# Optimization experiments

Hardware: AMD Instinct MI355X
Metric: run time of the kernel (lower is better)

## Reference

```python
import jax, jax.numpy as jnp
from jax import lax

D_MODEL = 1024
BATCH = 2
SEQ = 8192
DEPTH = 2
DEC_BATCH = 8
DEC_SEQ = 2048

N_META = 16
MIX_WIDTH = D_MODEL
ATT_HEADS = 8
QK_NOPE = 64
QK_ROPE = 32
V_HEAD = 64
Q_LORA = 256
KV_LORA = 128
ATT_WIDTH = ATT_HEADS * V_HEAD
RWKV_HEAD = 64
RWKV_WIDTH = MIX_WIDTH - ATT_WIDTH
RWKV_HEADS = RWKV_WIDTH // RWKV_HEAD
DECAY_LORA = 64
ICLR_LORA = 64
GATE_LORA = 160
N_DIR = 2
D_FF = 2816
Q_BLOCK = 128
ROPE_THETA = 10000.0
RMS_EPS = 1e-6
LNX_EPS = 64e-5
MLA_COLS = Q_LORA + KV_LORA + QK_ROPE
RWKV_COLS = 3 * RWKV_WIDTH + N_DIR * DECAY_LORA + N_DIR * ICLR_LORA + GATE_LORA
IN_COLS = MLA_COLS + RWKV_COLS


def rmsnorm(x, g):
    xf = x.astype(jnp.float32)
    y = xf * lax.rsqrt(jnp.mean(xf * xf, axis=-1, keepdims=True) + RMS_EPS)
    return (y * g.astype(jnp.float32)).astype(x.dtype)


def swiglu(x, w_gate, w_up, w_down):
    return (jax.nn.silu(x @ w_gate) * (x @ w_up)) @ w_down


def rope_tables(length, dim):
    inv = 1.0 / (ROPE_THETA ** (jnp.arange(0, dim, 2, dtype=jnp.float32) / dim))
    ang = jnp.arange(length, dtype=jnp.float32)[:, None] * inv[None, :]
    return jnp.cos(ang), jnp.sin(ang)


def apply_rope(x, cos, sin):
    half = x.shape[-1] // 2
    x1 = x[..., :half].astype(jnp.float32)
    x2 = x[..., half:].astype(jnp.float32)
    return jnp.concatenate([x1 * cos - x2 * sin, x2 * cos + x1 * sin], axis=-1).astype(x.dtype)


def mla_attention(p_mla, q_norm, w_uq, kv_norm, w_ukv):
    b, l, _ = p_mla.shape
    c_q = rmsnorm(p_mla[..., :Q_LORA], q_norm)
    c_kv = rmsnorm(p_mla[..., Q_LORA:Q_LORA + KV_LORA], kv_norm)
    q = (c_q @ w_uq).reshape(b, l, ATT_HEADS, QK_NOPE + QK_ROPE)
    kv = (c_kv @ w_ukv).reshape(b, l, ATT_HEADS, QK_NOPE + V_HEAD)
    cos, sin = rope_tables(l, QK_ROPE)
    q_nope = q[..., :QK_NOPE]
    q_rope = apply_rope(q[..., QK_NOPE:], cos[:, None, :], sin[:, None, :])
    k_rope = apply_rope(p_mla[..., Q_LORA + KV_LORA:], cos, sin)
    k_nope = kv[..., :QK_NOPE]
    v = kv[..., QK_NOPE:]
    scale = (QK_NOPE + QK_ROPE) ** -0.5
    n_blk = -(-l // Q_BLOCK)
    pad = n_blk * Q_BLOCK - l

    def blocks(t):
        t = jnp.pad(t, ((0, 0), (0, pad), (0, 0), (0, 0)))
        return jnp.moveaxis(t.reshape(b, n_blk, Q_BLOCK, ATT_HEADS, t.shape[-1]), 1, 0)

    def attend(qb):
        qn, qr = qb
        s = jnp.einsum('bqhd,bkhd->bhqk', qn, k_nope) + jnp.einsum('bqhr,bkr->bhqk', qr, k_rope)
        pr = jax.nn.softmax(s.astype(jnp.float32) * scale, axis=-1)
        return jnp.einsum('bhqk,bkhd->bqhd', pr.astype(v.dtype), v)

    o = lax.map(attend, (blocks(q_nope), blocks(q_rope)))
    return jnp.moveaxis(o, 0, 1).reshape(b, n_blk * Q_BLOCK, ATT_WIDTH)[:, :l]


def token_shift_centred(p, mu):
    prev = jnp.pad(p, ((0, 0), (1, 0), (0, 0)))[:, :-1]
    nxt = jnp.pad(p, ((0, 0), (0, 1), (0, 0)))[:, 1:]
    return p + mu[0] * (prev - p) + mu[1] * (nxt - p)


def to_scan(t):
    t = jnp.moveaxis(t.astype(jnp.float32), 1, 0)
    t = jnp.stack([t[:, :, 0], t[::-1, :, 1]], axis=1)
    return t.reshape(t.shape[0], N_DIR, t.shape[2], RWKV_HEADS, RWKV_HEAD)


def rwkv7_scan(r, w, k, v, aa, bb):
    b = r.shape[2]
    s0 = jnp.zeros((N_DIR, b, RWKV_HEADS, RWKV_HEAD, RWKV_HEAD), jnp.float32)

    def step(S, inp):
        rt, wt, kt, vt, at, bt = inp
        sa = jnp.einsum('dbhvk,dbhk->dbhv', S, at)
        S = S * wt[..., None, :] + sa[..., :, None] * bt[..., None, :] + vt[..., :, None] * kt[..., None, :]
        return S, jnp.einsum('dbhvk,dbhk->dbhv', S, rt)

    _, ys = lax.scan(step, s0, (r, w, k, v, aa, bb))
    return ys


def rwkv7_bidir(p_rwkv, shift_mu, decay_w0, decay_w2, iclr_a0, iclr_a2, gate_g2,
                key_k_k, key_k_a, bonus_r_k, lnx_w, lnx_b):
    b, l, _ = p_rwkv.shape
    C = RWKV_WIDTH
    p = token_shift_centred(p_rwkv, shift_mu)
    o1 = 3 * C
    o2 = o1 + N_DIR * DECAY_LORA
    o3 = o2 + N_DIR * ICLR_LORA
    r = p[..., :C]
    k = p[..., C:2 * C]
    v = p[..., 2 * C:o1]
    dw = p[..., o1:o2].reshape(b, l, N_DIR, DECAY_LORA)
    da = p[..., o2:o3].reshape(b, l, N_DIR, ICLR_LORA)
    dg = p[..., o3:]
    wl = (decay_w0 + jnp.einsum('bldr,drc->bldc', jnp.tanh(dw), decay_w2)).astype(jnp.float32)
    wl = -jax.nn.softplus(-wl) - 0.5
    decay = jnp.exp(-jnp.exp(wl))
    a = jax.nn.sigmoid((iclr_a0 + jnp.einsum('bldr,drc->bldc', da, iclr_a2)).astype(jnp.float32))
    g = jax.nn.sigmoid(dg) @ gate_g2
    kk = (k * key_k_k).astype(jnp.float32).reshape(b, l, RWKV_HEADS, RWKV_HEAD)
    kk = (kk / jnp.maximum(jnp.linalg.norm(kk, axis=-1, keepdims=True), 1e-12)).reshape(b, l, C)
    k_dir = k.astype(jnp.float32)[:, :, None, :] * (1.0 + (a - 1.0) * key_k_a.astype(jnp.float32))
    both = lambda t: jnp.broadcast_to(t[:, :, None, :], (b, l, N_DIR, C))
    ys = rwkv7_scan(to_scan(both(r)), to_scan(decay), to_scan(k_dir), to_scan(both(v)),
                    to_scan(both(-kk)), to_scan(kk[:, :, None, :] * a))
    y = jnp.moveaxis(ys[:, 0] + ys[::-1, 1], 0, 1)
    mu = jnp.mean(y, axis=-1, keepdims=True)
    var = jnp.mean(jnp.square(y - mu), axis=-1, keepdims=True)
    yn = ((y - mu) * lax.rsqrt(var + LNX_EPS)).reshape(b, l, C) * lnx_w + lnx_b
    rh = r.astype(jnp.float32).reshape(b, l, RWKV_HEADS, RWKV_HEAD)
    kh = jnp.sum(k_dir, axis=2).reshape(b, l, RWKV_HEADS, RWKV_HEAD)
    vh = v.astype(jnp.float32).reshape(b, l, RWKV_HEADS, RWKV_HEAD)
    bonus = (jnp.sum(rh * kh * bonus_r_k, axis=-1, keepdims=True) * vh).reshape(b, l, C)
    return ((yn + bonus) * g.astype(jnp.float32)).astype(p_rwkv.dtype)


def encode(x, meta_tokens, ffn1_norm, ffn1_w_gate, ffn1_w_up, ffn1_w_down, mix_norm, w_in, shift_mu,
           q_norm, w_uq, kv_norm, w_ukv, decay_w0, decay_w2, iclr_a0, iclr_a2, gate_g2, key_k_k,
           key_k_a, bonus_r_k, lnx_w, lnx_b, w_out, ffn2_norm, ffn2_w_gate, ffn2_w_up, ffn2_w_down,
           final_norm):
    b = x.shape[0]
    meta = jnp.broadcast_to(meta_tokens.astype(x.dtype)[None], (b, N_META, D_MODEL))
    h = jnp.concatenate([meta, x], axis=1)
    for i in range(DEPTH):
        h = h + 0.5 * swiglu(rmsnorm(h, ffn1_norm[i]), ffn1_w_gate[i], ffn1_w_up[i], ffn1_w_down[i])
        proj = rmsnorm(h, mix_norm[i]) @ w_in[i]
        att = mla_attention(proj[..., :MLA_COLS], q_norm[i], w_uq[i], kv_norm[i], w_ukv[i])
        rw = rwkv7_bidir(proj[..., MLA_COLS:], shift_mu[i], decay_w0[i], decay_w2[i], iclr_a0[i],
                         iclr_a2[i], gate_g2[i], key_k_k[i], key_k_a[i], bonus_r_k[i], lnx_w[i], lnx_b[i])
        h = h + jnp.concatenate([att, rw], axis=-1) @ w_out[i]
        h = h + 0.5 * swiglu(rmsnorm(h, ffn2_norm[i]), ffn2_w_gate[i], ffn2_w_up[i], ffn2_w_down[i])
    return rmsnorm(h, final_norm)[:, N_META:]


def setup_inputs(seed: int = 0) -> dict:
    key = jax.random.key(seed)
    ks = jax.random.split(key, 40)
    f32 = jnp.float32
    nrm = lambda k, shape, fan_in: jax.random.normal(k, shape, f32) * fan_in ** -0.5
    gain = lambda k, shape: 1.0 + 0.02 * jax.random.normal(k, shape, f32)
    L = DEPTH
    C = RWKV_WIDTH
    return {
        'x_prompt': jax.random.normal(ks[0], (BATCH, SEQ, D_MODEL), f32),
        'x_sample': jax.random.normal(ks[1], (DEC_BATCH, DEC_SEQ, D_MODEL), f32),
        'meta_tokens': jax.random.normal(ks[2], (N_META, D_MODEL), f32),
        'ffn1_norm': gain(ks[3], (L, D_MODEL)),
        'ffn1_w_gate': nrm(ks[4], (L, D_MODEL, D_FF), D_MODEL),
        'ffn1_w_up': nrm(ks[5], (L, D_MODEL, D_FF), D_MODEL),
        'ffn1_w_down': nrm(ks[6], (L, D_FF, D_MODEL), D_FF),
        'mix_norm': gain(ks[7], (L, D_MODEL)),
        'w_in': nrm(ks[8], (L, D_MODEL, IN_COLS), D_MODEL),
        'shift_mu': jax.random.uniform(ks[9], (L, 2, RWKV_COLS), f32, 0.0, 0.5),
        'q_norm': gain(ks[10], (L, Q_LORA)),
        'w_uq': nrm(ks[11], (L, Q_LORA, ATT_HEADS * (QK_NOPE + QK_ROPE)), Q_LORA),
        'kv_norm': gain(ks[12], (L, KV_LORA)),
        'w_ukv': nrm(ks[13], (L, KV_LORA, ATT_HEADS * (QK_NOPE + V_HEAD)), KV_LORA),
        'decay_w0': jax.random.uniform(ks[14], (L, N_DIR, C), f32, -6.0, 1.0),
        'decay_w2': nrm(ks[15], (L, N_DIR, DECAY_LORA, C), DECAY_LORA),
        'iclr_a0': 0.1 * jax.random.normal(ks[16], (L, N_DIR, C), f32),
        'iclr_a2': nrm(ks[17], (L, N_DIR, ICLR_LORA, C), ICLR_LORA),
        'gate_g2': nrm(ks[18], (L, GATE_LORA, C), GATE_LORA),
        'key_k_k': 0.85 + 0.02 * jax.random.normal(ks[19], (L, C), f32),
        'key_k_a': gain(ks[20], (L, C)),
        'bonus_r_k': 0.1 * jax.random.normal(ks[21], (L, RWKV_HEADS, RWKV_HEAD), f32),
        'lnx_w': gain(ks[22], (L, C)),
        'lnx_b': 0.02 * jax.random.normal(ks[23], (L, C), f32),
        'w_out': nrm(ks[24], (L, MIX_WIDTH, D_MODEL), MIX_WIDTH),
        'ffn2_norm': gain(ks[25], (L, D_MODEL)),
        'ffn2_w_gate': nrm(ks[26], (L, D_MODEL, D_FF), D_MODEL),
        'ffn2_w_up': nrm(ks[27], (L, D_MODEL, D_FF), D_MODEL),
        'ffn2_w_down': nrm(ks[28], (L, D_FF, D_MODEL), D_FF),
        'final_norm': gain(ks[29], (D_MODEL,)),
    }


def reference(x_prompt, x_sample, meta_tokens, ffn1_norm, ffn1_w_gate, ffn1_w_up, ffn1_w_down, mix_norm,
              w_in, shift_mu, q_norm, w_uq, kv_norm, w_ukv, decay_w0, decay_w2, iclr_a0, iclr_a2, gate_g2,
              key_k_k, key_k_a, bonus_r_k, lnx_w, lnx_b, w_out, ffn2_norm, ffn2_w_gate, ffn2_w_up,
              ffn2_w_down, final_norm):
    weights = (meta_tokens, ffn1_norm, ffn1_w_gate, ffn1_w_up, ffn1_w_down, mix_norm, w_in, shift_mu,
               q_norm, w_uq, kv_norm, w_ukv, decay_w0, decay_w2, iclr_a0, iclr_a2, gate_g2, key_k_k,
               key_k_a, bonus_r_k, lnx_w, lnx_b, w_out, ffn2_norm, ffn2_w_gate, ffn2_w_up, ffn2_w_down,
               final_norm)
    y_prompt = encode(x_prompt, *weights)
    y_sample = encode(x_sample, *weights)
    return (y_prompt, y_sample)
```

## Files before the change

kernel.hip:

```cpp
#include <hip/hip_runtime.h>
#include <hip/hip_cooperative_groups.h>
#include <cstdio>
namespace cg = cooperative_groups;

typedef unsigned short u16;
typedef __attribute__((ext_vector_type(8))) short bf16x8;
typedef __attribute__((ext_vector_type(16))) float f32x16;
#define DI __device__ __forceinline__
#define MFMA(a, b, c) __builtin_amdgcn_mfma_f32_32x32x16_bf16((a), (b), (c), 0, 0, 0)

constexpr int T = 32928, TP = 33024, LPR = 8208, LSM = 2064, NMT = 129;
constexpr int NTHR = 512;
constexpr float RMS_EPS = 1e-6f, LNX_EPS = 64e-5f;
constexpr float QSCALE = 0.10206207261596575f * 1.4426950408889634f;
constexpr int OFF_IN = 0, OFF_UQ = 2621440, OFF_UKV = 2818048, OFF_DEC = 2949120, OFF_A = 3014656, OFF_G = 3080192, OFF_OUT = 3178496, WM_ELEMS = 4227072;
constexpr int OFF_WD = 5767168, WF_ELEMS = 8650752;
constexpr int SMEM_BYTES = 149504;

__constant__ double ROPE_INV[16] = {1.0, 0.5623413251903491, 0.31622776601683794, 0.1778279410038923, 0.1, 0.05623413251903491,
  0.031622776601683794, 0.01778279410038923, 0.01, 0.005623413251903491, 0.0031622776601683794, 0.001778279410038923,
  0.001, 0.0005623413251903491, 0.00031622776601683794, 0.0001778279410038923};

struct Params {
  const float *x_prompt, *x_sample, *meta, *ffn1_norm, *ffn1_wg, *ffn1_wu, *ffn1_wd, *mix_norm, *w_in, *shift_mu, *q_norm, *w_uq,
// ... 29 lines not shown
  x += __int_as_float(__builtin_amdgcn_update_dpp(0, __float_as_int(x), 0x141, 0xf, 0xf, false));
  return x;
}
DI float sum16(float x) {
  x += __int_as_float(__builtin_amdgcn_update_dpp(0, __float_as_int(x), 0x128, 0xf, 0xf, false));
  x += __int_as_float(__builtin_amdgcn_update_dpp(0, __float_as_int(x), 0x124, 0xf, 0xf, false));
  x += __int_as_float(__builtin_amdgcn_update_dpp(0, __float_as_int(x), 0x122, 0xf, 0xf, false));
  x += __int_as_float(__builtin_amdgcn_update_dpp(0, __float_as_int(x), 0x121, 0xf, 0xf, false));
  return x;
}
DI float rstd16(const float* ssq, int m) {
  float s = 0.f;
#pragma unroll
  for (int c = 0; c < 16; ++c) s += ssq[(size_t)c * TP + m];
  return rsqrtf(s * (1.f / 1024.f) + RMS_EPS);
}

struct CJob { const float* src; const float* gain; u16* dst; int K, N, ld, map, nkt; };
DI int rowmap(int map, int n) {
  if (map == 1) return (n >> 5) * 64 + (n & 31);
  if (map == 2) return (n >> 5) * 64 + 32 + (n & 31);
  if (map == 3) return n < 416 ? n : n + 96;
  return n;
}
DI void conv_tile(const CJob& jb, int t, char* smem) {
  float* tile = (float*)smem;
  const int tid = tidx();
  const int kt = t % jb.nkt, ntile = t / jb.nkt;
  const int k0 = kt * 64, n0 = ntile * 64;
  const int tx = tid & 63, ty = tid >> 6;
#pragma unroll
  for (int i = 0; i < 8; ++i) {
    int k = k0 + ty + 8 * i;
    float v = 0.f;
    if (k < jb.K) { v = jb.src[(size_t)k * jb.N + n0 + tx]; if (jb.gain) v *= jb.gain[k]; }
    tile[(ty + 8 * i) * 65 + tx] = v;
  }
  __syncthreads();
  const int ny = tid >> 3, kx = tid & 7;
  uint4 o;
  o.x = pack2(tile[(kx * 8 + 0) * 65 + ny], tile[(kx * 8 + 1) * 65 + ny]);
  o.y = pack2(tile[(kx * 8 + 2) * 65 + ny], tile[(kx * 8 + 3) * 65 + ny]);
  o.z = pack2(tile[(kx * 8 + 4) * 65 + ny], tile[(kx * 8 + 5) * 65 + ny]);
  o.w = pack2(tile[(kx * 8 + 6) * 65 + ny], tile[(kx * 8 + 7) * 65 + ny]);
  *(uint4*)(jb.dst + (size_t)rowmap(jb.map, n0 + ny) * jb.ld + k0 + kx * 8) = o;
  __syncthreads();
}
constexpr int NCONV_FFN = 2112, NCONV_MIX = 1032;
DI void conv_ffn(CP p, int l, int f, int t, char* smem) {
  CJob jb;
  u16* slot = (l == 1 && f == 0) ? p.kn : p.wF;
  const float* wg = f ? p.ffn2_wg : p.ffn1_wg; const float* wu = f ? p.ffn2_wu : p.ffn1_wu; const float* wd = f ? p.ffn2_wd : p.ffn1_wd;
  const float* nr = f ? p.ffn2_norm : p.ffn1_norm;
  if (t < 704) { jb = CJob{wg + (size_t)l * 1024 * 2816, nr + l * 1024, slot, 1024, 2816, 1024, 1, 16}; }
  else if (t < 1408) { t -= 704; jb = CJob{wu + (size_t)l * 1024 * 2816, nr + l * 1024, slot, 1024, 2816, 1024, 2, 16}; }
  else { t -= 1408; jb = CJob{wd + (size_t)l * 2816 * 1024, nullptr, slot + OFF_WD, 2816, 1024, 2816, 0, 44}; }
  conv_tile(jb, t, smem);
}
DI void conv_mix(CP p, int l, int t, char* smem) {
  CJob jb;
  if (t < 592) jb = CJob{p.w_in + (size_t)l * 1024 * 2368, p.mix_norm + l * 1024, p.wM + OFF_IN, 1024, 2368, 1024, 3, 16};
  else if (t < 640) { t -= 592; jb = CJob{p.w_uq + (size_t)l * 256 * 768, p.q_norm + l * 256, p.wM + OFF_UQ, 256, 768, 256, 0, 4}; }
  else if (t < 672) { t -= 640; jb = CJob{p.w_ukv + (size_t)l * 128 * 1024, p.kv_norm + l * 128, p.wM + OFF_UKV, 128, 1024, 128, 0, 2}; }
  else if (t < 688) { t -= 672; int d = t >> 3; t &= 7; jb = CJob{p.decay_w2 + (size_t)(l * 2 + d) * 64 * 512, nullptr, p.wM + OFF_DEC + d * 32768, 64, 512, 64, 0, 1}; }
  else if (t < 704) { t -= 688; int d = t >> 3; t &= 7; jb = CJob{p.iclr_a2 + (size_t)(l * 2 + d) * 64 * 512, nullptr, p.wM + OFF_A + d * 32768, 64, 512, 64, 0, 1}; }
  else if (t < 728) { t -= 704; jb = CJob{p.gate_g2 + (size_t)l * 160 * 512, nullptr, p.wM + OFF_G, 160, 512, 192, 0, 3}; }
  else if (t < 984) { t -= 728; jb = CJob{p.w_out + (size_t)l * 1024 * 1024, nullptr, p.wM + OFF_OUT, 1024, 1024, 1024, 0, 16}; }
  else {
    t -= 984;
    size_t base = (t < 24) ? (size_t)416 * 1024 + (size_t)t * 4096 : (size_t)2464 * 1024 + (size_t)(t - 24) * 4096;
    *(uint4*)(p.wM + OFF_IN + base + tidx() * 8) = make_uint4(0, 0, 0, 0);
    return;
  }
  conv_tile(jb, t, smem);
}

struct GArgs { const u16 *a0, *a1; int ld0, ld1, split, ks0; const u16* W; int K; int layer; float scale; };
enum { EPI_UP = 0, EPI_RES = 1, EPI_INPROJ = 2, EPI_Q = 3, EPI_KV = 4, EPI_POST = 5 };

DI uint4 load_gate(CP p, int layer, int m, int k) {
  uint4 z = make_uint4(0, 0, 0, 0);
  if (m >= T || k >= 160) return z;
  int s, pos, L; row2seq(m, s, pos, L);
  const u16* pb = p.regB + (size_t)m * 1952 + 1792 + k;
  uint4 c = *(const uint4*)pb;
  uint4 pm = pos > 0 ? *(const uint4*)(pb - 1952) : z;
  uint4 pp = pos + 1 < L ? *(const uint4*)(pb + 1952) : z;
  const float* mu0 = p.shift_mu + (size_t)(layer * 2 + 0) * 1952 + 1792 + k;
  const float* mu1 = p.shift_mu + (size_t)(layer * 2 + 1) * 1952 + 1792 + k;
  unsigned cc[4] = {c.x, c.y, c.z, c.w}, mm[4] = {pm.x, pm.y, pm.z, pm.w}, nn[4] = {pp.x, pp.y, pp.z, pp.w};
  unsigned o[4];
#pragma unroll
  for (int e = 0; e < 4; ++e) {
    float c0 = bflo(cc[e]), c1 = bfhi(cc[e]);
    float x0 = c0 + mu0[2 * e] * (bflo(mm[e]) - c0) + mu1[2 * e] * (bflo(nn[e]) - c0);
    float x1 = c1 + mu0[2 * e + 1] * (bfhi(mm[e]) - c1) + mu1[2 * e + 1] * (bfhi(nn[e]) - c1);
    o[e] = pack2(sigmoidf_(x0), sigmoidf_(x1));
  }
  return make_uint4(o[0], o[1], o[2], o[3]);
}

template <int MODE>
DI uint4 load_a(CP p, const GArgs& g, int row, int kt, int kc) {
  if (MODE == 1) return load_gate(p, g.layer, row, kt * 64 + kc * 8);
  const u16* ap = (kt < g.split) ? g.a0 + (size_t)row * g.ld0 + kt * g.ks0 : g.a1 + (size_t)row * g.ld1 + (kt - g.split) * 64;
  return *(const uint4*)(ap + kc * 8);
}

DI u16* halo_ptr(CP p) { return (u16*)p.out + (size_t)TP * 1024 + (size_t)TP * 768 + (size_t)TP * 32; }
DI uint4 ldg16(const u16* p) { uint4 v = *(const uint4*)p; return v; }
DI void sts16(u16* p, uint4 v) { *(uint4*)p = v; }
DI void store4(u16* dst, float a, float b, float c, float d) { *(uint2*)dst = make_uint2(pack2(a, b), pack2(c, d)); }

template <int MODE, int EPI, int BN>
DI void gemm_tile(CP p, const GArgs& g, int mt, int nt, char* smem) {
  constexpr int WN = BN / 64, WM = 8 / WN, MI = 256 / WM / 32, NWC = BN / 64;
  u16* As = (u16*)smem;
  u16* Ws = As + 2 * 256 * 72;
  const int tid = tidx(), lane = tid & 63, wv = tid >> 6, wm = wv / WN, wn = wv % WN, l32 = lane & 31, hh = lane >> 5;
  const int m0 = mt * 256, n0 = nt * BN;
  const int nk = g.K >> 6;
  f32x16 acc[MI][2];
#pragma unroll
  for (int i = 0; i < MI; ++i)
#pragma unroll
    for (int j = 0; j < 2; ++j)
#pragma unroll
      for (int r = 0; r < 16; ++r) acc[i][j][r] = 0.f;
  uint4 ra0[4], ra1[4], rw0[4], rw1[4];
#define GLA(KT, DA, I) { const int c_ = tid + (I) * 512; DA[I] = load_a<MODE>(p, g, m0 + (c_ >> 3), (KT), c_ & 7); }
#define GLW(KT, DW, I) if ((I) < NWC) { const int c_ = tid + (I) * 512; DW[I] = ldg16(g.W + (size_t)(n0 + (c_ >> 3)) * g.K + (KT) * 64 + (c_ & 7) * 8); }
#define GLOAD(KT, DA, DW) do { GLA(KT, DA, 0) GLA(KT, DA, 1) GLA(KT, DA, 2) GLA(KT, DA, 3) GLW(KT, DW, 0) GLW(KT, DW, 1) GLW(KT, DW, 2) GLW(KT, DW, 3) } while (0)
#define LSA(BUF, DA, I) { const int c_ = tid + (I) * 512; sts16(As + ((BUF) * 256 + (c_ >> 3)) * 72 + (c_ & 7) * 8, DA[I]); }
#define LSW(BUF, DW, I) if ((I) < NWC) { const int c_ = tid + (I) * 512; sts16(Ws + ((BUF) * BN + (c_ >> 3)) * 72 + (c_ & 7) * 8, DW[I]); }
#define LSTORE(BUF, DA, DW) do { LSA(BUF, DA, 0) LSA(BUF, DA, 1) LSA(BUF, DA, 2) LSA(BUF, DA, 3) LSW(BUF, DW, 0) LSW(BUF, DW, 1) LSW(BUF, DW, 2) LSW(BUF, DW, 3) } while (0)
  auto compute = [&](int buf) {
    const u16* Ab = As + buf * 256 * 72 + (wm * (MI * 32) + l32) * 72 + hh * 8;
    const u16* Wb = Ws + buf * BN * 72 + (wn * 64 + l32) * 72 + hh * 8;
#pragma unroll
    for (int ks = 0; ks < 4; ++ks) {
      bf16x8 wf0 = *(const bf16x8*)(Wb + ks * 16);
      bf16x8 wf1 = *(const bf16x8*)(Wb + 32 * 72 + ks * 16);
#pragma unroll
      for (int i = 0; i < MI; ++i) {
        bf16x8 xf = *(const bf16x8*)(Ab + i * 32 * 72 + ks * 16);
        acc[i][0] = MFMA(wf0, xf, acc[i][0]);
        acc[i][1] = MFMA(wf1, xf, acc[i][1]);
      }
    }
  };
  if (true) {
    char* L0 = smem;
    constexpr int BUFB = (256 + BN) * 128;
    constexpr int NBUF = BN == 128 ? 3 : 2;
    constexpr int NGL = 4 + BN / 64;
    const int gl_row = lane >> 3;
    auto issue = [&](int kt, int buf) {
      char* lb = L0 + buf * BUFB;
#pragma unroll
      for (int i = 0; i < 4; ++i) {
        const int seg = wv * 4 + i, row = seg * 8 + gl_row;
        const int c = (lane & 7) ^ ((row >> 1) & 7);
        const u16* ap = (kt < g.split) ? g.a0 + (size_t)(m0 + row) * g.ld0 + kt * g.ks0 : g.a1 + (size_t)(m0 + row) * g.ld1 + (kt - g.split) * 64;
        __builtin_amdgcn_global_load_lds((const unsigned*)(ap + c * 8), (__attribute__((address_space(3))) unsigned*)(lb + seg * 1024 + lane * 16), 16, 0, 0);
      }
#pragma unroll
      for (int i = 0; i < BN / 64; ++i) {
        const int seg = wv * (BN / 64) + i, row = seg * 8 + gl_row;
        const int c = (lane & 7) ^ ((row >> 1) & 7);
        __builtin_amdgcn_global_load_lds((const unsigned*)(g.W + (size_t)(n0 + row) * g.K + kt * 64 + c * 8),
                                         (__attribute__((address_space(3))) unsigned*)(lb + 256 * 128 + seg * 1024 + lane * 16), 16, 0, 0);
      }
    };
    auto compute2 = [&](int buf) {
      const char* lb = L0 + buf * BUFB;
#pragma unroll
      for (int ks = 0; ks < 4; ++ks) {
        const int c = ks * 2 + hh;
        bf16x8 wf[2], xf[MI];
#pragma unroll
        for (int j = 0; j < 2; ++j) { const int r = wn * 64 + j * 32 + l32; wf[j] = *(const bf16x8*)(lb + 256 * 128 + r * 128 + ((c ^ ((r >> 1) & 7)) << 4)); }
#pragma unroll
        for (int i = 0; i < MI; ++i) { const int r = wm * (MI * 32) + i * 32 + l32; xf[i] = *(const bf16x8*)(lb + r * 128 + ((c ^ ((r >> 1) & 7)) << 4)); }
#pragma unroll
        for (int i = 0; i < MI; ++i) {
          acc[i][0] = MFMA(wf[0], xf[i], acc[i][0]);
          acc[i][1] = MFMA(wf[1], xf[i], acc[i][1]);
        }
      }
    };
    if (NBUF == 3) {
      issue(0, 0);
      if (nk > 1) { issue(1, 1); asm volatile("s_waitcnt vmcnt(6)" ::: "memory"); }
      else asm volatile("s_waitcnt vmcnt(0)" ::: "memory");
      asm volatile("s_waitcnt lgkmcnt(0)" ::: "memory");
      __builtin_amdgcn_s_barrier();
      int buf = 0;
      for (int kt = 0; kt < nk; ++kt) {
        const int b2 = buf == 0 ? 2 : buf - 1;
        if (kt + 2 < nk) issue(kt + 2, b2);
        compute2(buf);
        if (kt + 2 < nk) asm volatile("s_waitcnt vmcnt(6)" ::: "memory");
        else asm volatile("s_waitcnt vmcnt(0)" ::: "memory");
        asm volatile("s_waitcnt lgkmcnt(0)" ::: "memory");
        __builtin_amdgcn_s_barrier();
        buf = buf == 2 ? 0 : buf + 1;
      }
    } else {
      issue(0, 0);
      asm volatile("s_waitcnt vmcnt(0)" ::: "memory");
      __syncthreads();
      for (int kt = 0; kt < nk; ++kt) {
        const int buf = kt & 1;
        if (kt + 1 < nk) issue(kt + 1, buf ^ 1);
        compute2(buf);
        asm volatile("s_waitcnt vmcnt(0)" ::: "memory");
        __syncthreads();
      }
    }
    __syncthreads();
  } else {
    GLOAD(0, ra0, rw0);
    LSTORE(0, ra0, rw0);
    __syncthreads();
    for (int kt = 0; kt < nk; ++kt) {
      const int buf = kt & 1;
      if (kt + 1 < nk) GLOAD(kt + 1, ra0, rw0);
      compute(buf);
      if (kt + 1 < nk) LSTORE(buf ^ 1, ra0, rw0);
      __syncthreads();
    }
  }
#undef GLOAD
#undef LSTORE
  const int nw = n0 + wn * 64;
#pragma unroll
  for (int i = 0; i < MI; ++i) {
    const int m = m0 + wm * (MI * 32) + i * 32 + l32;
    if (EPI == EPI_UP) {
      const float rs = rstd16(p.ssq, m);
      const int hb0 = nw >> 1;
#pragma unroll
      for (int gq = 0; gq < 4; ++gq) {
        float v[4];
#pragma unroll
        for (int r = 0; r < 4; ++r) {
          float gt = acc[i][0][4 * gq + r] * rs, up = acc[i][1][4 * gq + r] * rs;
          v[r] = gt * sigmoidf_(gt) * up;
        }
        int hid = hb0 + 8 * gq + 4 * hh;
        u16* dst = hid < 1408 ? p.regB + (size_t)m * 1408 + hid : (u16*)p.out + (size_t)m * 1408 + (hid - 1408);
        store4(dst, v[0], v[1], v[2], v[3]);
      }
    } else if (EPI == EPI_RES) {
      float ss = 0.f;
#pragma unroll
      for (int j = 0; j < 2; ++j)
#pragma unroll
        for (int gq = 0; gq < 4; ++gq) {
          u16* hp = p.hb + (size_t)m * 1024 + nw + j * 32 + 8 * gq + 4 * hh;
          uint2 old = *(const uint2*)hp;
          float h0 = bflo(old.x) + g.scale * acc[i][j][4 * gq + 0];
          float h1 = bfhi(old.x) + g.scale * acc[i][j][4 * gq + 1];
          float h2 = bflo(old.y) + g.scale * acc[i][j][4 * gq + 2];
          float h3 = bfhi(old.y) + g.scale * acc[i][j][4 * gq + 3];
          unsigned p0 = pack2(h0, h1), p1 = pack2(h2, h3);
          *(uint2*)hp = make_uint2(p0, p1);
          float r0 = bflo(p0), r1 = bfhi(p0), r2 = bflo(p1), r3 = bfhi(p1);
          ss += r0 * r0 + r1 * r1 + r2 * r2 + r3 * r3;
        }
      ss += __shfl_xor(ss, 32);
      if (hh == 0) p.ssq[(size_t)(nw >> 6) * TP + m] = ss;
    } else if (EPI == EPI_INPROJ) {
      const float rs = rstd16(p.ssq, m);
      int s, pos, L; row2seq(m < T ? m : 0, s, pos, L);
      float ss = 0.f;
#pragma unroll
      for (int j = 0; j < 2; ++j) {
        const int nb = nw + j * 32;
        if (nb == 384) {
          u16* kr = (u16*)p.out + (size_t)TP * 1024 + (size_t)TP * 768 + (size_t)m * 32;
#pragma unroll
          for (int gq = 0; gq < 2; ++gq) {
            float o1[4], o2[4];
#pragma unroll
            for (int r = 0; r < 4; ++r) {
              int ii = 8 * gq + 4 * hh + r;
              float c = p.ropec[pos * 16 + ii], sn = p.ropes[pos * 16 + ii];
              float x1 = acc[i][j][4 * gq + r] * rs, x2 = acc[i][j][4 * (gq + 2) + r] * rs;
              o1[r] = x1 * c - x2 * sn; o2[r] = x2 * c + x1 * sn;
            }
            store4(kr + 8 * gq + 4 * hh, o1[0], o1[1], o1[2], o1[3]);
            store4(kr + 16 + 8 * gq + 4 * hh, o2[0], o2[1], o2[2], o2[3]);
          }
        } else {
#pragma unroll
          for (int gq = 0; gq < 4; ++gq) {
            int n = nb + 8 * gq + 4 * hh;
            unsigned p0 = pack2(acc[i][j][4 * gq] * rs, acc[i][j][4 * gq + 1] * rs);
            unsigned p1 = pack2(acc[i][j][4 * gq + 2] * rs, acc[i][j][4 * gq + 3] * rs);
            if (n < 512) {
              *(uint2*)((u16*)p.out + (size_t)m * 512 + n) = make_uint2(p0, p1);
              float r0 = bflo(p0), r1 = bfhi(p0), r2 = bflo(p1), r3 = bfhi(p1);
              ss += r0 * r0 + r1 * r1 + r2 * r2 + r3 * r3;
            } else if (n - 512 < 1952) {
              *(uint2*)(p.regB + (size_t)m * 1952 + (n - 512)) = make_uint2(p0, p1);
              if (m < T && ((pos & 63) == 0 || (pos & 63) == 63)) {
                const int ch = (s < 2 ? s * 129 : 258 + (s - 2) * 33) + (pos >> 6);
                *(uint2*)(halo_ptr(p) + ((size_t)ch * 2 + ((pos & 63) ? 1 : 0)) * 1952 + (n - 512)) = make_uint2(p0, p1);
              }
            }
          }
        }
      }
      if (nw < 384) {
        ss += __shfl_xor(ss, 32);
        if (hh == 0) p.ssqq[(size_t)(nw >> 6) * TP + m] = ss;
      }
    } else if (EPI == EPI_Q) {
      float sq = p.ssqq[m] + p.ssqq[(size_t)TP + m] + p.ssqq[(size_t)2 * TP + m] + p.ssqq[(size_t)3 * TP + m];
      const float rs = rsqrtf(sq * (1.f / 256.f) + RMS_EPS) * QSCALE;
      int s, pos, L; row2seq(m < T ? m : 0, s, pos, L);
      u16* qrow = (u16*)p.out + (size_t)TP * 1024 + (size_t)m * 768;
#pragma unroll
      for (int j = 0; j < 2; ++j) {
        const int nb = nw + j * 32;
        if (((nb >> 5) % 3) == 2) {
#pragma unroll
          for (int gq = 0; gq < 2; ++gq) {
            float o1[4], o2[4];
#pragma unroll
            for (int r = 0; r < 4; ++r) {
              int ii = 8 * gq + 4 * hh + r;
              float c = p.ropec[pos * 16 + ii], sn = p.ropes[pos * 16 + ii];
              float x1 = acc[i][j][4 * gq + r] * rs, x2 = acc[i][j][4 * (gq + 2) + r] * rs;
              o1[r] = x1 * c - x2 * sn; o2[r] = x2 * c + x1 * sn;
            }
            store4(qrow + nb + 8 * gq + 4 * hh, o1[0], o1[1], o1[2], o1[3]);
            store4(qrow + nb + 16 + 8 * gq + 4 * hh, o2[0], o2[1], o2[2], o2[3]);
          }
        } else {
#pragma unroll
          for (int gq = 0; gq < 4; ++gq)
            store4(qrow + nb + 8 * gq + 4 * hh, acc[i][j][4 * gq] * rs, acc[i][j][4 * gq + 1] * rs, acc[i][j][4 * gq + 2] * rs, acc[i][j][4 * gq + 3] * rs);
        }
      }
    } else if (EPI == EPI_KV) {
      if (m < T) {
        float sq = p.ssqq[(size_t)4 * TP + m] + p.ssqq[(size_t)5 * TP + m];
        const float rs = rsqrtf(sq * (1.f / 128.f) + RMS_EPS);
        int s, pos, L; row2seq(m, s, pos, L);
        const int head = nw >> 7;
        const int ppos = (pos & ~15) | (pos & 3) | (((pos >> 3) & 1) << 2) | (((pos >> 2) & 1) << 3);
#pragma unroll
        for (int j = 0; j < 2; ++j) {
          const int jj = (nw & 127) + j * 32;
#pragma unroll
          for (int gq = 0; gq < 4; ++gq) {
            int c = jj + 8 * gq + 4 * hh;
            if (jj < 64) {
              store4(p.kn + (size_t)m * 512 + head * 64 + c, acc[i][j][4 * gq] * rs, acc[i][j][4 * gq + 1] * rs, acc[i][j][4 * gq + 2] * rs, acc[i][j][4 * gq + 3] * rs);
            } else {
#pragma unroll
              for (int r = 0; r < 4; ++r) {
                int dv = c - 64 + r;
                p.vt[(size_t)seq_start(s) * 512 + (size_t)(head * 64 + dv) * L + ppos] = f2bf(acc[i][j][4 * gq + r] * rs);
              }
            }
          }
        }
      }
    } else if (EPI == EPI_POST) {
      if (m < T) {
        int s, pos, L; row2seq(m, s, pos, L);
        const int hd = nw >> 6;
        u16* yb = (u16*)p.out + (size_t)m * 1024;
        float y[2][16];
        float sum = 0.f;
#pragma unroll
        for (int j = 0; j < 2; ++j)
#pragma unroll
          for (int gq = 0; gq < 4; ++gq) {
            int n = nw + j * 32 + 8 * gq + 4 * hh;
            uint2 a = *(const uint2*)(yb + n), b = *(const uint2*)(yb + 512 + n);
            y[j][4 * gq + 0] = bflo(a.x) + bflo(b.x); y[j][4 * gq + 1] = bfhi(a.x) + bfhi(b.x);
            y[j][4 * gq + 2] = bflo(a.y) + bflo(b.y); y[j][4 * gq + 3] = bfhi(a.y) + bfhi(b.y);
            sum += y[j][4 * gq] + y[j][4 * gq + 1] + y[j][4 * gq + 2] + y[j][4 * gq + 3];
          }
        sum += __shfl_xor(sum, 32);
        const float mu = sum * (1.f / 64.f);
        float vs = 0.f;
#pragma unroll
        for (int j = 0; j < 2; ++j)
#pragma unroll
          for (int r = 0; r < 16; ++r) { float dlt = y[j][r] - mu; vs += dlt * dlt; }
        vs += __shfl_xor(vs, 32);
        const float rstd = rsqrtf(vs * (1.f / 64.f) + LNX_EPS);
        const float bsum = p.bsc[(size_t)m * 8 + hd] + p.bsc[((size_t)TP + m) * 8 + hd];
        const u16* vb = p.regB + (size_t)m * 1952 + 1024;
#pragma unroll
        for (int j = 0; j < 2; ++j)
#pragma unroll
          for (int gq = 0; gq < 4; ++gq) {
            int n = nw + j * 32 + 8 * gq + 4 * hh;
            uint2 c = *(const uint2*)(vb + n);
            float cv[4] = {bflo(c.x), bfhi(c.x), bflo(c.y), bfhi(c.y)};
            float o[4];
#pragma unroll
            for (int r = 0; r < 4; ++r) {
              float vsh = cv[r];
              float yn = (y[j][4 * gq + r] - mu) * rstd * p.lnx_w[g.layer * 512 + n + r] + p.lnx_b[g.layer * 512 + n + r];
              o[r] = (yn + bsum * vsh) * acc[i][j][4 * gq + r];
            }
            store4(yb + n, o[0], o[1], o[2], o[3]);
          }
      }
    }
  }
}

template <int MODE, int EPI, int BN = 128>
DI void gemm_phase_item(CP p, const GArgs& g, int item, int NT, char* smem) {
  const int grp = item / (8 * NT);
  const int gsz = min(8, NMT - grp * 8);
  const int idx = item - grp * 8 * NT;
  gemm_tile<MODE, EPI, BN>(p, g, grp * 8 + idx % gsz, idx / gsz, smem);
}

template <int MODE, int EPI, int BN>
DI void gemm_phase(CP p, const GArgs& g, int NT, char* smem) {
  const int x = blockIdx.x & 7, j = blockIdx.x >> 3, nj = gridDim.x >> 3;
  const int owned = (NMT - x + 7) >> 3;
  const int total = owned * NT;
  for (int e = j; e < total; e += nj) {
    const int grp = e / (8 * NT);
    const int gsz = min(8, owned - grp * 8);
    const int rem = e - grp * 8 * NT;
    const int mi = rem % gsz, nt = rem / gsz;
    gemm_tile<MODE, EPI, BN>(p, g, x + 8 * (grp * 8 + mi), nt, smem);
  }
}

DI void attn_item(CP p, int s, int hd, int qb, char* smem, bool dostore = true) {
  u16* Ks = (u16*)smem;
  u16* Vs = Ks + 3 * 64 * 104;
  const int tid = tidx(), lane = tid & 63, wv = tid >> 6, l32 = lane & 31, hh = lane >> 5;
  const int L = seq_len(s), r0 = seq_start(s);
  const u16* Qb = (const u16*)p.out + (size_t)TP * 1024;
  const u16* KR = Qb + (size_t)TP * 768;
  const int qpos = qb * 256 + wv * 32 + l32;
  const bool wvalid = (qb * 256 + wv * 32) < L;
  const int qrow = r0 + min(qpos, L - 1);
  bf16x8 qf[6];
#pragma unroll
  for (int ks = 0; ks < 6; ++ks) qf[ks] = *(const bf16x8*)(Qb + (size_t)qrow * 768 + hd * 96 + ks * 16 + hh * 8);
  f32x16 o[2];
#pragma unroll
  for (int u = 0; u < 2; ++u)
#pragma unroll
    for (int r = 0; r < 16; ++r) o[u][r] = 0.f;
  float mrun = -1e30f, lrun = 0.f;
  const int nt = (L + 63) >> 6;
  const u16* vtb = p.vt + (size_t)r0 * 512 + (size_t)hd * 64 * L;
  uint4 rg[3];
  auto ldc = [&](int kt, int c) -> uint4 {
    const bool isk = c < 768;
    const int key = c / 12, cc = c - key * 12, kpos = min(kt * 64 + key, L - 1);
    const u16* srck = cc < 8 ? p.kn + (size_t)(r0 + kpos) * 512 + hd * 64 + cc * 8 : KR + (size_t)(r0 + kpos) * 32 + (cc - 8) * 8;
    const int c2 = c - 768, dv = (c2 >> 3) & 63, kc = c2 & 7, kp0 = min(kt * 64 + kc * 8, L - 8);
    const u16* srcv = vtb + (size_t)dv * L + kp0;
    return ldg16(isk ? srck : srcv);
  };
  auto stc = [&](int st3, int c, uint4 v, int kt) {
    const bool isk = c < 768;
    const int key = c / 12, cc = c - key * 12, c2 = c - 768, dv = (c2 >> 3) & 63, kc = c2 & 7;
    const bool masked = isk ? (kt * 64 + key >= L) : (kt * 64 + kc * 8 >= L);
    if (masked) v = make_uint4(0, 0, 0, 0);
    u16* dst = isk ? Ks + (st3 * 64 + key) * 104 + cc * 8 : Vs + (st3 * 64 + dv) * 72 + kc * 8;
    sts16(dst, v);
  };
  auto qk = [&](int st3, f32x16* st) {
#pragma unroll
    for (int t = 0; t < 2; ++t) {
#pragma unroll
      for (int r = 0; r < 16; ++r) st[t][r] = 0.f;
      const u16* kb = Ks + (st3 * 64 + t * 32 + l32) * 104 + hh * 8;
      bf16x8 kf[6];
#pragma unroll
      for (int ks = 0; ks < 6; ++ks) kf[ks] = *(const bf16x8*)(kb + ks * 16);
#pragma unroll
      for (int ks = 0; ks < 6; ++ks) st[t] = MFMA(kf[ks], qf[ks], st[t]);
    }
  };
  rg[0] = ldc(0, tid); rg[1] = ldc(0, tid + 512); if (tid < 256) rg[2] = ldc(0, tid + 1024);
  stc(0, tid, rg[0], 0); stc(0, tid + 512, rg[1], 0); if (tid < 256) stc(0, tid + 1024, rg[2], 0);
  if (nt > 1) {
    rg[0] = ldc(1, tid); rg[1] = ldc(1, tid + 512); if (tid < 256) rg[2] = ldc(1, tid + 1024);
    stc(1, tid, rg[0], 1); stc(1, tid + 512, rg[1], 1); if (tid < 256) stc(1, tid + 1024, rg[2], 1);
  }
  __syncthreads();
  f32x16 sc[2], sn[2];
  if (wvalid) qk(0, sc);
  int st_cur = 0;
  for (int kt = 0; kt < nt; ++kt) {
    const int st_nxt = st_cur == 2 ? 0 : st_cur + 1, st_ld = st_nxt == 2 ? 0 : st_nxt + 1;
    if (kt + 2 < nt) { rg[0] = ldc(kt + 2, tid); rg[1] = ldc(kt + 2, tid + 512); if (tid < 256) rg[2] = ldc(kt + 2, tid + 1024); }
    if (wvalid) {
      if (kt + 1 < nt) qk(st_nxt, sn);
      if (kt == nt - 1) {
#pragma unroll
        for (int t = 0; t < 2; ++t)
#pragma unroll
          for (int r = 0; r < 16; ++r) if (kt * 64 + t * 32 + crow(r, hh) >= L) sc[t][r] = -1e30f;
      }
      bf16x8 vfr[2][2][2];
#pragma unroll
      for (int t = 0; t < 2; ++t)
#pragma unroll
        for (int s2 = 0; s2 < 2; ++s2)
#pragma unroll
          for (int u = 0; u < 2; ++u) vfr[t][s2][u] = *(const bf16x8*)(Vs + (st_cur * 64 + u * 32 + l32) * 72 + t * 32 + s2 * 16 + hh * 8);
      float mx = -1e30f;
#pragma unroll
      for (int t = 0; t < 2; ++t)
#pragma unroll
        for (int r = 0; r < 16; ++r) mx = fmaxf(mx, sc[t][r]);
      mx = fmaxf(mx, __shfl_xor(mx, 32));
      const float mnew = fmaxf(mrun, mx);
      const float alpha = __builtin_amdgcn_exp2f(mrun - mnew);
      float ls = 0.f;
#pragma unroll
      for (int t = 0; t < 2; ++t)
#pragma unroll
        for (int r = 0; r < 16; ++r) { float pv = __builtin_amdgcn_exp2f(sc[t][r] - mnew); sc[t][r] = pv; ls += pv; }
      lrun = lrun * alpha + ls; mrun = mnew;
#pragma unroll
      for (int u = 0; u < 2; ++u)
#pragma unroll
        for (int r = 0; r < 16; ++r) o[u][r] *= alpha;
#pragma unroll
      for (int t = 0; t < 2; ++t)
#pragma unroll
        for (int s2 = 0; s2 < 2; ++s2) {
          uint4 pk;
          pk.x = pack2(sc[t][8 * s2 + 0], sc[t][8 * s2 + 1]); pk.y = pack2(sc[t][8 * s2 + 2], sc[t][8 * s2 + 3]);
          pk.z = pack2(sc[t][8 * s2 + 4], sc[t][8 * s2 + 5]); pk.w = pack2(sc[t][8 * s2 + 6], sc[t][8 * s2 + 7]);
          bf16x8 pf = __builtin_bit_cast(bf16x8, pk);
#pragma unroll
          for (int u = 0; u < 2; ++u) o[u] = MFMA(vfr[t][s2][u], pf, o[u]);
        }
      if (kt + 1 < nt) { sc[0] = sn[0]; sc[1] = sn[1]; }
    }
    if (kt + 2 < nt) { stc(st_ld, tid, rg[0], kt + 2); stc(st_ld, tid + 512, rg[1], kt + 2); if (tid < 256) stc(st_ld, tid + 1024, rg[2], kt + 2); }
    __syncthreads();
    st_cur = st_nxt;
  }
  if (wvalid) {
    float lt = lrun + __shfl_xor(lrun, 32);
    const float inv = 1.f / lt;
    if (qpos < L && dostore) {
      u16* dst = (u16*)p.out + (size_t)TP * 1024 + (size_t)(r0 + qpos) * 768 + hd * 96;
#pragma unroll
      for (int u = 0; u < 2; ++u)
#pragma unroll
        for (int gq = 0; gq < 4; ++gq)
          store4(dst + u * 32 + 8 * gq + 4 * hh, o[u][4 * gq] * inv, o[u][4 * gq + 1] * inv, o[u][4 * gq + 2] * inv, o[u][4 * gq + 3] * inv);
    }
  }
}

DI void scan_block(CP p, int layer, int s, int d, int hd, char* smem) {
  float* OP = (float*)smem;
  float* WA = OP + 32 * 392;
  float* YB = WA + 2 * 32 * 64;
  u16* XL = (u16*)(YB + 32 * 64);
  float* MU = (float*)(XL + 2 * 32 * 72);
  float* CS = MU + 5 * 2 * 64;
  const int tid = tidx(), lane = tid & 63, wv = tid >> 6, l32 = lane & 31, hh = lane >> 5;
  const int L = seq_len(s), r0 = seq_start(s);
  const int sj = tid >> 4, q = tid & 15;
  const int rloc = lane >> 3, cg8 = lane & 7, row = wv * 8 + rloc;
  const int aoff[5] = {hd * 64, 512 + hd * 64, 1024 + hd * 64, 1536 + d * 64, 1664 + d * 64};
  __syncthreads();
  for (int i = tid; i < 640; i += NTHR) {
    int a = i >> 7, w = (i >> 6) & 1, c = i & 63;
    int off = a == 0 ? aoff[0] : a == 1 ? aoff[1] : a == 2 ? aoff[2] : a == 3 ? aoff[3] : aoff[4];
    MU[i] = p.shift_mu[(size_t)(layer * 2 + w) * 1952 + off + c];
  }
  if (tid < 64) {
    CS[tid] = p.key_k_k[layer * 512 + hd * 64 + tid];
    CS[64 + tid] = p.key_k_a[layer * 512 + hd * 64 + tid];
    CS[128 + tid] = p.bonus_r_k[layer * 512 + hd * 64 + tid];
  }
  const int mat = (wv >> 1) & 1, ntile = wv & 1;
  bf16x8 wfr[4];
  {
    const u16* wb = p.wM + (mat ? OFF_A : OFF_DEC) + (size_t)(d * 512 + hd * 64 + ntile * 32 + l32) * 64 + hh * 8;
#pragma unroll
    for (int ks = 0; ks < 4; ++ks) wfr[ks] = *(const bf16x8*)(wb + ks * 16);
  }
  const float bias = mat ? p.iclr_a0[(size_t)(layer * 2 + d) * 512 + hd * 64 + ntile * 32 + l32]
                         : p.decay_w0[(size_t)(layer * 2 + d) * 512 + hd * 64 + ntile * 32 + l32];
  __syncthreads();
  float S[8];
#pragma unroll
  for (int i = 0; i < 8; ++i) S[i] = 0.f;
  const int nch = (L + 31) >> 5;
  uint2 raw[15];
  float r4[4], k4[4], kk4[4], v4[4];

  auto prefetch = [&](int c) {
    const int sidx = c * 32 + sj;
    const bool valid = sidx < L;
    const int tok = d == 0 ? sidx : L - 1 - sidx;
    const u16* base = p.regB + (size_t)(r0 + tok) * 1952 + 4 * q;
#pragma unroll
    for (int a = 0; a < 5; ++a) {
      const int off = a == 0 ? aoff[0] : a == 1 ? aoff[1] : a == 2 ? aoff[2] : a == 3 ? aoff[3] : aoff[4];
      raw[a * 3 + 0] = (valid && tok > 0) ? *(const uint2*)(base - 1952 + off) : make_uint2(0, 0);
      raw[a * 3 + 1] = valid ? *(const uint2*)(base + off) : make_uint2(0, 0);
      raw[a * 3 + 2] = (valid && tok + 1 < L) ? *(const uint2*)(base + 1952 + off) : make_uint2(0, 0);
    }
  };
  auto shift4 = [&](int a, float* x) {
    const float4 m0 = *(const float4*)(MU + (a * 2 + 0) * 64 + 4 * q);
    const float4 m1 = *(const float4*)(MU + (a * 2 + 1) * 64 + 4 * q);
    const uint2 pm = raw[a * 3], c = raw[a * 3 + 1], pp = raw[a * 3 + 2];
    float c0 = bflo(c.x), c1 = bfhi(c.x), c2 = bflo(c.y), c3 = bfhi(c.y);
    x[0] = c0 + m0.x * (bflo(pm.x) - c0) + m1.x * (bflo(pp.x) - c0);
    x[1] = c1 + m0.y * (bfhi(pm.x) - c1) + m1.y * (bfhi(pp.x) - c1);
    x[2] = c2 + m0.z * (bflo(pm.y) - c2) + m1.z * (bflo(pp.y) - c2);
    x[3] = c3 + m0.w * (bfhi(pm.y) - c3) + m1.w * (bfhi(pp.y) - c3);
  };
  auto stage = [&](int c) {
    shift4(0, r4); shift4(1, k4); shift4(2, v4);
    float xw[4], xa[4];
    shift4(3, xw); shift4(4, xa);
#pragma unroll
    for (int e = 0; e < 4; ++e) xw[e] = 1.f - 2.f / (__expf(2.f * xw[e]) + 1.f);
    store4(XL + sj * 72 + 4 * q, xw[0], xw[1], xw[2], xw[3]);
    store4(XL + 32 * 72 + sj * 72 + 4 * q, xa[0], xa[1], xa[2], xa[3]);
    {
      const float4 kkw = *(const float4*)(CS + 4 * q);
      float x0 = k4[0] * kkw.x, x1 = k4[1] * kkw.y, x2 = k4[2] * kkw.z, x3 = k4[3] * kkw.w;
      float ss = sum16(x0 * x0 + x1 * x1 + x2 * x2 + x3 * x3);
      float inv = 1.f / fmaxf(sqrtf(ss), 1e-12f);
      kk4[0] = x0 * inv; kk4[1] = x1 * inv; kk4[2] = x2 * inv; kk4[3] = x3 * inv;
    }
    __syncthreads();
    if (wv < 4) {
      f32x16 acc;
#pragma unroll
      for (int r = 0; r < 16; ++r) acc[r] = 0.f;
      const u16* xb = XL + mat * 32 * 72 + l32 * 72 + hh * 8;
#pragma unroll
      for (int ks = 0; ks < 4; ++ks) acc = MFMA(*(const bf16x8*)(xb + ks * 16), wfr[ks], acc);
#pragma unroll
      for (int r = 0; r < 16; ++r) {
        float x = acc[r] + bias;
        float sg = sigmoidf_(x);
        float val = mat ? sg : __expf(-0.6065306597126334f * sg);
        WA[(mat * 32 + crow(r, hh)) * 64 + ntile * 32 + l32] = val;
      }
    }
    __syncthreads();
    {
      const float4 w4 = *(const float4*)(WA + sj * 64 + 4 * q);
      const float4 a4 = *(const float4*)(WA + (32 + sj) * 64 + 4 * q);
      const float4 ka = *(const float4*)(CS + 64 + 4 * q);
      const float4 brk = *(const float4*)(CS + 128 + 4 * q);
      const float wv4[4] = {w4.x, w4.y, w4.z, w4.w}, av4[4] = {a4.x, a4.y, a4.z, a4.w};
      const float kav[4] = {ka.x, ka.y, ka.z, ka.w}, bkv[4] = {brk.x, brk.y, brk.z, brk.w};
      float aa[4], wr[4], bb[4], kd[4];
      float br = 0.f, kr = 0.f, bs = 0.f;
#pragma unroll
      for (int e = 0; e < 4; ++e) {
        aa[e] = -kk4[e]; wr[e] = wv4[e] * r4[e]; bb[e] = kk4[e] * av4[e];
        kd[e] = k4[e] * (1.f + (av4[e] - 1.f) * kav[e]);
        br += bb[e] * r4[e]; kr += kd[e] * r4[e]; bs += r4[e] * kd[e] * bkv[e];
      }
      br = sum16(br); kr = sum16(kr); bs = sum16(bs);
      float* o = OP + sj * 392 + 4 * q;
      *(float4*)(o) = make_float4(aa[0], aa[1], aa[2], aa[3]);
      *(float4*)(o + 64) = make_float4(wr[0], wr[1], wr[2], wr[3]);
      *(float4*)(o + 128) = w4;
      *(float4*)(o + 192) = make_float4(bb[0], bb[1], bb[2], bb[3]);
      *(float4*)(o + 256) = make_float4(kd[0], kd[1], kd[2], kd[3]);
      *(float4*)(o + 320) = make_float4(v4[0], v4[1], v4[2], v4[3]);
      if (q == 0) {
        OP[sj * 392 + 384] = br; OP[sj * 392 + 385] = kr;
        const int sidx = c * 32 + sj;
        if (sidx < L) { const int tok = d == 0 ? sidx : L - 1 - sidx; p.bsc[((size_t)d * TP + r0 + tok) * 8 + hd] = bs; }
      }
    }
    __syncthreads();
  };

  prefetch(0);
  stage(0);
  for (int c = 0; c < nch; ++c) {
    if (c + 1 < nch) prefetch(c + 1);
    const int nst = min(32, L - c * 32);
    for (int jj = 0; jj < nst; ++jj) {
      const float* o = OP + jj * 392;
      const float4 a0 = *(const float4*)(o + cg8 * 8), a1 = *(const float4*)(o + cg8 * 8 + 4);
      const float4 y0 = *(const float4*)(o + 64 + cg8 * 8), y1 = *(const float4*)(o + 64 + cg8 * 8 + 4);
      const float4 w0 = *(const float4*)(o + 128 + cg8 * 8), w1 = *(const float4*)(o + 128 + cg8 * 8 + 4);
      const float4 b0 = *(const float4*)(o + 192 + cg8 * 8), b1 = *(const float4*)(o + 192 + cg8 * 8 + 4);
// ... 597 lines not shown
```

Baseline: 7.403 ms.

## Rebalance GEMM tail tiles, triple-buffer BN=64, simplify attention to double buffering

The GEMM phase now gives each block-group 16 full M-tile groups and spreads the last partial M tile as BN=64 tiles across all blocks in reverse order. It also enables triple buffering for BN=64 tiles, with matching vmcnt waits. The attention item drops its 3-stage K/V ring and software-pipelined QK in favour of a simpler 2-stage buffer, with boundary masking done at load time. This trades attention prefetch depth for lower register and LDS pressure and better GEMM load balance.

```diff
diff --git a/kernel.hip b/kernel.hip
--- a/kernel.hip
+++ b/kernel.hip
@@ -205,7 +205,7 @@
   if (true) {
     char* L0 = smem;
     constexpr int BUFB = (256 + BN) * 128;
-    constexpr int NBUF = BN == 128 ? 3 : 2;
+    constexpr int NBUF = BN <= 128 ? 3 : 2;
     constexpr int NGL = 4 + BN / 64;
     const int gl_row = lane >> 3;
     auto issue = [&](int kt, int buf) {
@@ -244,7 +244,7 @@
     };
     if (NBUF == 3) {
       issue(0, 0);
-      if (nk > 1) { issue(1, 1); asm volatile("s_waitcnt vmcnt(6)" ::: "memory"); }
+      if (nk > 1) { issue(1, 1); if (BN == 128) asm volatile("s_waitcnt vmcnt(6)" ::: "memory"); else asm volatile("s_waitcnt vmcnt(5)" ::: "memory"); }
       else asm volatile("s_waitcnt vmcnt(0)" ::: "memory");
       asm volatile("s_waitcnt lgkmcnt(0)" ::: "memory");
       __builtin_amdgcn_s_barrier();
@@ -253,7 +253,7 @@
         const int b2 = buf == 0 ? 2 : buf - 1;
         if (kt + 2 < nk) issue(kt + 2, b2);
         compute2(buf);
-        if (kt + 2 < nk) asm volatile("s_waitcnt vmcnt(6)" ::: "memory");
+        if (kt + 2 < nk) { if (BN == 128) asm volatile("s_waitcnt vmcnt(6)" ::: "memory"); else asm volatile("s_waitcnt vmcnt(5)" ::: "memory"); }
         else asm volatile("s_waitcnt vmcnt(0)" ::: "memory");
         asm volatile("s_waitcnt lgkmcnt(0)" ::: "memory");
         __builtin_amdgcn_s_barrier();
@@ -483,20 +483,19 @@
 template <int MODE, int EPI, int BN>
 DI void gemm_phase(CP p, const GArgs& g, int NT, char* smem) {
   const int x = blockIdx.x & 7, j = blockIdx.x >> 3, nj = gridDim.x >> 3;
-  const int owned = (NMT - x + 7) >> 3;
-  const int total = owned * NT;
+  const int total = 16 * NT;
   for (int e = j; e < total; e += nj) {
     const int grp = e / (8 * NT);
-    const int gsz = min(8, owned - grp * 8);
     const int rem = e - grp * 8 * NT;
-    const int mi = rem % gsz, nt = rem / gsz;
-    gemm_tile<MODE, EPI, BN>(p, g, x + 8 * (grp * 8 + mi), nt, smem);
-  }
+    gemm_tile<MODE, EPI, BN>(p, g, x + 8 * (grp * 8 + (rem & 7)), rem >> 3, smem);
+  }
+  const int ntail = NT * (BN / 64);
+  for (int e = (int)gridDim.x - 1 - (int)blockIdx.x; e < ntail; e += gridDim.x) gemm_tile<MODE, EPI, 64>(p, g, NMT - 1, e, smem);
 }
 
 DI void attn_item(CP p, int s, int hd, int qb, char* smem, bool dostore = true) {
   u16* Ks = (u16*)smem;
-  u16* Vs = Ks + 3 * 64 * 104;
+  u16* Vs = Ks + 2 * 64 * 104;
   const int tid = tidx(), lane = tid & 63, wv = tid >> 6, l32 = lane & 31, hh = lane >> 5;
   const int L = seq_len(s), r0 = seq_start(s);
   const u16* Qb = (const u16*)p.out + (size_t)TP * 1024;
@@ -517,67 +516,49 @@
   const u16* vtb = p.vt + (size_t)r0 * 512 + (size_t)hd * 64 * L;
   uint4 rg[3];
   auto ldc = [&](int kt, int c) -> uint4 {
-    const bool isk = c < 768;
-    const int key = c / 12, cc = c - key * 12, kpos = min(kt * 64 + key, L - 1);
-    const u16* srck = cc < 8 ? p.kn + (size_t)(r0 + kpos) * 512 + hd * 64 + cc * 8 : KR + (size_t)(r0 + kpos) * 32 + (cc - 8) * 8;
-    const int c2 = c - 768, dv = (c2 >> 3) & 63, kc = c2 & 7, kp0 = min(kt * 64 + kc * 8, L - 8);
-    const u16* srcv = vtb + (size_t)dv * L + kp0;
-    return ldg16(isk ? srck : srcv);
+    uint4 z = make_uint4(0, 0, 0, 0);
+    if (c < 768) {
+      int key = c / 12, cc = c - key * 12, kpos = kt * 64 + key;
+      if (kpos >= L) return z;
+      const u16* src = cc < 8 ? p.kn + (size_t)(r0 + kpos) * 512 + hd * 64 + cc * 8 : KR + (size_t)(r0 + kpos) * 32 + (cc - 8) * 8;
+      return *(const uint4*)src;
+    } else {
+      int c2 = c - 768, dv = c2 >> 3, kc = c2 & 7, kp0 = kt * 64 + kc * 8;
+      if (kp0 >= L) return z;
+      return *(const uint4*)(vtb + (size_t)dv * L + kp0);
+    }
   };
-  auto stc = [&](int st3, int c, uint4 v, int kt) {
-    const bool isk = c < 768;
-    const int key = c / 12, cc = c - key * 12, c2 = c - 768, dv = (c2 >> 3) & 63, kc = c2 & 7;
-    const bool masked = isk ? (kt * 64 + key >= L) : (kt * 64 + kc * 8 >= L);
-    if (masked) v = make_uint4(0, 0, 0, 0);
-    u16* dst = isk ? Ks + (st3 * 64 + key) * 104 + cc * 8 : Vs + (st3 * 64 + dv) * 72 + kc * 8;
-    sts16(dst, v);
-  };
-  auto qk = [&](int st3, f32x16* st) {
-#pragma unroll
-    for (int t = 0; t < 2; ++t) {
-#pragma unroll
-      for (int r = 0; r < 16; ++r) st[t][r] = 0.f;
-      const u16* kb = Ks + (st3 * 64 + t * 32 + l32) * 104 + hh * 8;
-      bf16x8 kf[6];
-#pragma unroll
-      for (int ks = 0; ks < 6; ++ks) kf[ks] = *(const bf16x8*)(kb + ks * 16);
-#pragma unroll
-      for (int ks = 0; ks < 6; ++ks) st[t] = MFMA(kf[ks], qf[ks], st[t]);
-    }
+  auto stc = [&](int buf, int c, uint4 v) {
+    if (c < 768) { int key = c / 12, cc = c - key * 12; *(uint4*)(Ks + (buf * 64 + key) * 104 + cc * 8) = v; }
+    else { int c2 = c - 768, dv = c2 >> 3, kc = c2 & 7; *(uint4*)(Vs + (buf * 64 + dv) * 72 + kc * 8) = v; }
   };
   rg[0] = ldc(0, tid); rg[1] = ldc(0, tid + 512); if (tid < 256) rg[2] = ldc(0, tid + 1024);
-  stc(0, tid, rg[0], 0); stc(0, tid + 512, rg[1], 0); if (tid < 256) stc(0, tid + 1024, rg[2], 0);
-  if (nt > 1) {
-    rg[0] = ldc(1, tid); rg[1] = ldc(1, tid + 512); if (tid < 256) rg[2] = ldc(1, tid + 1024);
-    stc(1, tid, rg[0], 1); stc(1, tid + 512, rg[1], 1); if (tid < 256) stc(1, tid + 1024, rg[2], 1);
-  }
+  stc(0, tid, rg[0]); stc(0, tid + 512, rg[1]); if (tid < 256) stc(0, tid + 1024, rg[2]);
   __syncthreads();
-  f32x16 sc[2], sn[2];
-  if (wvalid) qk(0, sc);
-  int st_cur = 0;
   for (int kt = 0; kt < nt; ++kt) {
-    const int st_nxt = st_cur == 2 ? 0 : st_cur + 1, st_ld = st_nxt == 2 ? 0 : st_nxt + 1;
-    if (kt + 2 < nt) { rg[0] = ldc(kt + 2, tid); rg[1] = ldc(kt + 2, tid + 512); if (tid < 256) rg[2] = ldc(kt + 2, tid + 1024); }
+    const int buf = kt & 1;
+    if (kt + 1 < nt) { rg[0] = ldc(kt + 1, tid); rg[1] = ldc(kt + 1, tid + 512); if (tid < 256) rg[2] = ldc(kt + 1, tid + 1024); }
     if (wvalid) {
-      if (kt + 1 < nt) qk(st_nxt, sn);
+      f32x16 st[2];
+#pragma unroll
+      for (int t = 0; t < 2; ++t) {
+#pragma unroll
+        for (int r = 0; r < 16; ++r) st[t][r] = 0.f;
+        const u16* kb = Ks + (buf * 64 + t * 32 + l32) * 104 + hh * 8;
+#pragma unroll
+        for (int ks = 0; ks < 6; ++ks) st[t] = MFMA(*(const bf16x8*)(kb + ks * 16), qf[ks], st[t]);
+      }
       if (kt == nt - 1) {
 #pragma unroll
         for (int t = 0; t < 2; ++t)
 #pragma unroll
-          for (int r = 0; r < 16; ++r) if (kt * 64 + t * 32 + crow(r, hh) >= L) sc[t][r] = -1e30f;
-      }
-      bf16x8 vfr[2][2][2];
+          for (int r = 0; r < 16; ++r) if (kt * 64 + t * 32 + crow(r, hh) >= L) st[t][r] = -1e30f;
+      }
+      float mx = -1e30f;
 #pragma unroll
       for (int t = 0; t < 2; ++t)
 #pragma unroll
-        for (int s2 = 0; s2 < 2; ++s2)
-#pragma unroll
-          for (int u = 0; u < 2; ++u) vfr[t][s2][u] = *(const bf16x8*)(Vs + (st_cur * 64 + u * 32 + l32) * 72 + t * 32 + s2 * 16 + hh * 8);
-      float mx = -1e30f;
-#pragma unroll
-      for (int t = 0; t < 2; ++t)
-#pragma unroll
-        for (int r = 0; r < 16; ++r) mx = fmaxf(mx, sc[t][r]);
+        for (int r = 0; r < 16; ++r) mx = fmaxf(mx, st[t][r]);
       mx = fmaxf(mx, __shfl_xor(mx, 32));
       const float mnew = fmaxf(mrun, mx);
       const float alpha = __builtin_amdgcn_exp2f(mrun - mnew);
@@ -585,7 +566,7 @@
 #pragma unroll
       for (int t = 0; t < 2; ++t)
 #pragma unroll
-        for (int r = 0; r < 16; ++r) { float pv = __builtin_amdgcn_exp2f(sc[t][r] - mnew); sc[t][r] = pv; ls += pv; }
+        for (int r = 0; r < 16; ++r) { float pv = __builtin_amdgcn_exp2f(st[t][r] - mnew); st[t][r] = pv; ls += pv; }
       lrun = lrun * alpha + ls; mrun = mnew;
 #pragma unroll
       for (int u = 0; u < 2; ++u)
@@ -596,17 +577,18 @@
 #pragma unroll
         for (int s2 = 0; s2 < 2; ++s2) {
           uint4 pk;
-          pk.x = pack2(sc[t][8 * s2 + 0], sc[t][8 * s2 + 1]); pk.y = pack2(sc[t][8 * s2 + 2], sc[t][8 * s2 + 3]);
-          pk.z = pack2(sc[t][8 * s2 + 4], sc[t][8 * s2 + 5]); pk.w = pack2(sc[t][8 * s2 + 6], sc[t][8 * s2 + 7]);
+          pk.x = pack2(st[t][8 * s2 + 0], st[t][8 * s2 + 1]); pk.y = pack2(st[t][8 * s2 + 2], st[t][8 * s2 + 3]);
+          pk.z = pack2(st[t][8 * s2 + 4], st[t][8 * s2 + 5]); pk.w = pack2(st[t][8 * s2 + 6], st[t][8 * s2 + 7]);
           bf16x8 pf = __builtin_bit_cast(bf16x8, pk);
 #pragma unroll
-          for (int u = 0; u < 2; ++u) o[u] = MFMA(vfr[t][s2][u], pf, o[u]);
-        }
-      if (kt + 1 < nt) { sc[0] = sn[0]; sc[1] = sn[1]; }
-    }
-    if (kt + 2 < nt) { stc(st_ld, tid, rg[0], kt + 2); stc(st_ld, tid + 512, rg[1], kt + 2); if (tid < 256) stc(st_ld, tid + 1024, rg[2], kt + 2); }
+          for (int u = 0; u < 2; ++u) {
+            bf16x8 vf = *(const bf16x8*)(Vs + (buf * 64 + u * 32 + l32) * 72 + t * 32 + s2 * 16 + hh * 8);
+            o[u] = MFMA(vf, pf, o[u]);
+          }
+        }
+    }
+    if (kt + 1 < nt) { stc(buf ^ 1, tid, rg[0]); stc(buf ^ 1, tid + 512, rg[1]); if (tid < 256) stc(buf ^ 1, tid + 1024, rg[2]); }
     __syncthreads();
-    st_cur = st_nxt;
   }
   if (wvalid) {
     float lt = lrun + __shfl_xor(lrun, 32);
```

Measured after the change: 7.370 ms. Within noise of the previous version (-0.5%).
